# Kernel optimization log

Hardware: AMD Instinct MI355X
Metric: run time of the kernel (lower is better)

## Reference

```python
import math
import jax, jax.numpy as jnp
from jax import lax
import numpy as np

D_MODEL = 2048
BATCH = 2
SEQ = 4096
DEPTH = 1

GRID_W = 64
CTX_LEN = 256
N_ADA = 9
D_FF = 5632
SSM_WIDTH = 1024
SSM_GROUP = 16
SSM_GROUPS = SSM_WIDTH // SSM_GROUP
SSM_STATE = 64
RET_HEADS = 8
RET_DK = 128
RET_DV = 256
RET_QK_WIDTH = RET_HEADS * RET_DK
RET_V_WIDTH = RET_HEADS * RET_DV
RET_CHUNK = 128
ROPE_BASE = 10000.0
NORM_EPS = 1e-6
MIX_SPLITS = (SSM_WIDTH, RET_QK_WIDTH, RET_QK_WIDTH, RET_V_WIDTH, RET_V_WIDTH, D_MODEL, D_MODEL)
MIX_IN_WIDTH = sum(MIX_SPLITS)


def rmsnorm(h, g):
    hf = h.astype(jnp.float32)
    hf = hf * lax.rsqrt(jnp.mean(hf * hf, axis=-1, keepdims=True) + NORM_EPS)
    return (hf * g.astype(jnp.float32)).astype(h.dtype)


def head_rmsnorm(o):
    of = o.astype(jnp.float32)
    return of * lax.rsqrt(jnp.mean(of * of, axis=-1, keepdims=True) + NORM_EPS)


def ada_pre(h, ada, i, g):
    return rmsnorm(h, g) * (1.0 + ada[:, :, 3 * i + 1]) + ada[:, :, 3 * i]


def ada_post(h, out, ada, i, g, res_w):
    return (h + res_w * ada[:, :, 3 * i + 2] * rmsnorm(out, g)).astype(h.dtype)


def swiglu(h, w_in, w_out):
    gt, up = jnp.split(h @ w_in, 2, axis=-1)
    return (jax.nn.silu(gt) * up) @ w_out


def _flip(t, axis, rev):
    return jnp.flip(t, axis=axis) if rev else t


def rope_1d(t, pos):
    half = t.shape[-1] // 2
    inv = ROPE_BASE ** (-jnp.arange(half, dtype=jnp.float32) / half)
    ang = pos.astype(jnp.float32)[:, None] * inv
    cos = jnp.cos(ang).astype(t.dtype)
    sin = jnp.sin(ang).astype(t.dtype)
    t1, t2 = t[..., :half], t[..., half:]
    return jnp.concatenate([t1 * cos - t2 * sin, t1 * sin + t2 * cos], axis=-1)


def rope_2d(t, row, col):
    half = t.shape[-1] // 2
    return jnp.concatenate([rope_1d(t[..., :half], row), rope_1d(t[..., half:], col)], axis=-1)


def split_heads(t, dh):
    b, l, _ = t.shape
    return t.reshape(b, l, -1, dh).transpose(0, 2, 1, 3)


def merge_heads(o):
    b, h, l, dh = o.shape
    return o.transpose(0, 2, 1, 3).reshape(b, l, h * dh)


def complex_affine_combine(e1, e2):
    a1r, a1i, b1r, b1i = e1
    a2r, a2i, b2r, b2i = e2
    ar = a2r * a1r - a2i * a1i
    ai = a2r * a1i + a2i * a1r
    br = a2r * b1r - a2i * b1i + b2r
    bi = a2r * b1i + a2i * b1r + b2i
    return ar, ai, br, bi


def s5_scan(u, lam_re, lam_im, log_step, b_re, b_im, c_re, c_im, h0_re, h0_im, with_output):
    f32 = jnp.float32
    lam_re, lam_im = lam_re.astype(f32), lam_im.astype(f32)
    b_re, b_im = b_re.astype(f32), b_im.astype(f32)
    step = jnp.exp(log_step.astype(f32))[:, None]
    mag = jnp.exp(lam_re * step)
    a_re, a_im = mag * jnp.cos(lam_im * step), mag * jnp.sin(lam_im * step)
    den = lam_re * lam_re + lam_im * lam_im
    num_re, num_im = a_re - 1.0, a_im
    k_re = (num_re * lam_re + num_im * lam_im) / den
    k_im = (num_im * lam_re - num_re * lam_im) / den
    bb_re = k_re[..., None] * b_re - k_im[..., None] * b_im
    bb_im = k_re[..., None] * b_im + k_im[..., None] * b_re
    x_re = jnp.einsum('blgc,gpc->lbgp', u, bb_re)
    x_im = jnp.einsum('blgc,gpc->lbgp', u, bb_im)
    x_re = x_re.at[0].add(a_re * h0_re - a_im * h0_im)
    x_im = x_im.at[0].add(a_re * h0_im + a_im * h0_re)
    seq_len = u.shape[1]
    ar = jnp.broadcast_to(a_re, (seq_len, 1) + a_re.shape)
    ai = jnp.broadcast_to(a_im, (seq_len, 1) + a_im.shape)
    _, _, h_re, h_im = lax.associative_scan(complex_affine_combine, (ar, ai, x_re, x_im), axis=0)
    final = (h_re[-1], h_im[-1])
    if not with_output:
        return None, final
    y = (jnp.einsum('lbgp,gcp->blgc', h_re, c_re.astype(f32))
         - jnp.einsum('lbgp,gcp->blgc', h_im, c_im.astype(f32)))
    return y, final


def retention_chunked(q, k, v, log_gamma, s0, strict, with_output):
    b, h, seq_len, dk = k.shape
    dv = v.shape[-1]
    n = seq_len // RET_CHUNK
    kc = k.reshape(b, h, n, RET_CHUNK, dk)
    vc = v.reshape(b, h, n, RET_CHUNK, dv)
    pos = jnp.arange(RET_CHUNK, dtype=jnp.float32)
    lg = log_gamma[:, None]
    w_end = jnp.exp(lg * (RET_CHUNK - 1.0 - pos))
    kv = jnp.einsum('bhncd,bhnce->nbhde', kc * w_end[None, :, None, :, None], vc)
    g_chunk = jnp.exp(log_gamma * RET_CHUNK)[None, :, None, None]

    def step(s, inc):
        return g_chunk * s + inc, s

    s_final, s_in = lax.scan(step, s0, kv)
    if not with_output:
        return None, s_final
    qc = q.reshape(b, h, n, RET_CHUNK, dk)
    diff = pos[:, None] - pos[None, :]
    mask = diff > 0 if strict else diff >= 0
    decay = jnp.where(mask, jnp.exp(lg[:, :, None] * jnp.where(mask, diff, 0.0)), 0.0)
    scores = jnp.einsum('bhnid,bhnjd->bhnij', qc, kc) * decay[None, :, None]
    o = jnp.einsum('bhnij,bhnje->bhnie', scores, vc)
    w_in = jnp.exp(lg * (pos + 1.0))
    o = o + jnp.einsum('bhnid,nbhde->bhnie', qc * w_in[None, :, None, :, None], s_in)
    return o.reshape(b, h, seq_len, dv), s_final


def merge_branches(y_ssm, o_ret, g, gs, gr, ssm_glu_w, ret_w_proj, mix_w_out):
    a = jax.nn.gelu(y_ssm)
    ga, gb = jnp.split(a @ ssm_glu_w, 2, axis=-1)
    ssm_branch = ga * jax.nn.sigmoid(gb)
    ret_branch = (jax.nn.silu(g) * o_ret) @ ret_w_proj
    merged = jax.nn.sigmoid(gs) * ssm_branch + jax.nn.sigmoid(gr) * ret_branch
    return merged @ mix_w_out


def token_mixer(u_x, u_c, w_in, lam_re, lam_im, log_step, b_re, b_im, c_re, c_im, d_skip,
                glu_w, decay_logit, ret_w_proj, w_out, with_ctx_out):
    f32 = jnp.float32
    b, seq_len, _ = u_x.shape
    ctx_len = u_c.shape[1]
    dt = u_x.dtype
    rows = seq_len // GRID_W
    row = jnp.repeat(jnp.arange(rows, dtype=jnp.int32), GRID_W)
    col = jnp.tile(jnp.arange(GRID_W, dtype=jnp.int32), rows)
    cuts = [int(v) for v in np.cumsum(MIX_SPLITS)[:-1]]
    s_x, q_x, k_x, v_x, g_x, gs_x, gr_x = jnp.split(u_x @ w_in, cuts, axis=-1)
    s_c, q_c, k_c, v_c, g_c, gs_c, gr_c = jnp.split(u_c @ w_in, cuts, axis=-1)

    us_x = s_x.astype(f32).reshape(b, seq_len, SSM_GROUPS, SSM_GROUP)
    us_c = s_c.astype(f32).reshape(b, ctx_len, SSM_GROUPS, SSM_GROUP)
    dg = d_skip.astype(f32).reshape(SSM_GROUPS, SSM_GROUP)
    y_x = dg * us_x
    y_c = dg * us_c
    h_zero = jnp.zeros((b, SSM_GROUPS, SSM_STATE), f32)
    for d in range(2):
        rev = d == 1
        prm = (lam_re[d], lam_im[d], log_step[d], b_re[d], b_im[d], c_re[d], c_im[d])
        yc_d, (hc_re, hc_im) = s5_scan(_flip(us_c, 1, rev), *prm, h_zero, h_zero, with_ctx_out)
        yx_d, _ = s5_scan(_flip(us_x, 1, rev), *prm, hc_re, hc_im, True)
        y_x = y_x + _flip(yx_d, 1, rev)
        if with_ctx_out:
            y_c = y_c + _flip(yc_d, 1, rev)

    q_scale = RET_DK ** -0.5
    qx = rope_2d(split_heads(q_x, RET_DK), row, col) * q_scale
    kx = rope_2d(split_heads(k_x, RET_DK), row, col)
    vx = split_heads(v_x, RET_DV)
    qc = split_heads(q_c, RET_DK) * q_scale
    kc = split_heads(k_c, RET_DK)
    vc = split_heads(v_c, RET_DV)
    log_gamma = jax.nn.log_sigmoid(decay_logit.astype(f32))
    s_zero = jnp.zeros((b, RET_HEADS, RET_DK, RET_DV), f32)
    ox_dirs = []
    oc_dirs = []
    for d in range(2):
        rev = d == 1
        oc_d, s_ctx = retention_chunked(_flip(qc, 2, rev), _flip(kc, 2, rev), _flip(vc, 2, rev),
                                        log_gamma[d], s_zero, rev, with_ctx_out)
        ox_d, _ = retention_chunked(_flip(qx, 2, rev), _flip(kx, 2, rev), _flip(vx, 2, rev),
                                    log_gamma[d], s_ctx, rev, True)
        ox_dirs.append(_flip(ox_d, 2, rev))
        if with_ctx_out:
            oc_dirs.append(_flip(oc_d, 2, rev))
    o_x = merge_heads(head_rmsnorm(ox_dirs[0] + ox_dirs[1])).astype(dt)

    out_x = merge_branches(y_x.reshape(b, seq_len, SSM_WIDTH).astype(dt), o_x, g_x, gs_x, gr_x,
                           glu_w, ret_w_proj, w_out)
    if not with_ctx_out:
        return out_x, None
    o_c = merge_heads(head_rmsnorm(oc_dirs[0] + oc_dirs[1])).astype(dt)
    out_c = merge_branches(y_c.reshape(b, ctx_len, SSM_WIDTH).astype(dt), o_c, g_c, gs_c, gr_c,
                           glu_w, ret_w_proj, w_out)
    return out_x, out_c


def setup_inputs(seed: int = 0) -> dict:
    key = jax.random.key(seed)
    ks = jax.random.split(key, 24)
    f32 = jnp.float32
    G, P, H = SSM_GROUPS, SSM_STATE, RET_HEADS

    def normal(k, shape, scale):
        return jax.random.normal(k, shape, f32) * scale

    n_idx = jnp.arange(P, dtype=f32)
    heads = jnp.arange(H, dtype=f32)
    decay_base = jnp.log(2.0 ** (5.0 + heads) - 1.0)
    return {
        "x": normal(ks[0], (BATCH, SEQ, D_MODEL), 1.0),
        "c": normal(ks[1], (BATCH, D_MODEL), 1.0),
        "ctx": normal(ks[2], (BATCH, CTX_LEN, D_MODEL), 1.0),
        "c_ctx": normal(ks[3], (D_MODEL,), 1.0),
        "ada_w": normal(ks[4], (DEPTH, D_MODEL, N_ADA * D_MODEL), 0.5 * D_MODEL ** -0.5),
        "ada_b": normal(ks[5], (DEPTH, N_ADA * D_MODEL), 0.02),
        "norm_g": 1.0 + normal(ks[6], (DEPTH, 6, D_MODEL), 0.02),
        "ffn_w_in": normal(ks[7], (DEPTH, 2, D_MODEL, 2 * D_FF), D_MODEL ** -0.5),
        "ffn_w_out": normal(ks[8], (DEPTH, 2, D_FF, D_MODEL), D_FF ** -0.5),
        "mix_w_in": normal(ks[9], (DEPTH, D_MODEL, MIX_IN_WIDTH), D_MODEL ** -0.5),
        "ssm_lam_re": -0.5 + normal(ks[10], (DEPTH, 2, G, P), 0.01),
        "ssm_lam_im": math.pi * n_idx + normal(ks[11], (DEPTH, 2, G, P), 0.01),
        "ssm_log_step": jax.random.uniform(ks[12], (DEPTH, 2, G), f32, math.log(1e-3), math.log(1e-1)),
        "ssm_b_re": normal(ks[13], (DEPTH, 2, G, P, SSM_GROUP), (2 * SSM_GROUP) ** -0.5),
        "ssm_b_im": normal(ks[14], (DEPTH, 2, G, P, SSM_GROUP), (2 * SSM_GROUP) ** -0.5),
        "ssm_c_re": normal(ks[15], (DEPTH, 2, G, SSM_GROUP, P), P ** -0.5),
        "ssm_c_im": normal(ks[16], (DEPTH, 2, G, SSM_GROUP, P), P ** -0.5),
        "ssm_d": normal(ks[17], (DEPTH, SSM_WIDTH), 1.0),
        "ssm_glu_w": normal(ks[18], (DEPTH, SSM_WIDTH, 2 * D_MODEL), SSM_WIDTH ** -0.5),
        "ret_decay_logit": decay_base + normal(ks[19], (DEPTH, 2, H), 0.05),
        "ret_w_proj": normal(ks[20], (DEPTH, RET_V_WIDTH, D_MODEL), RET_V_WIDTH ** -0.5),
        "mix_w_out": normal(ks[21], (DEPTH, D_MODEL, D_MODEL), D_MODEL ** -0.5),
    }


def reference(x, c, ctx, c_ctx, ada_w, ada_b, norm_g, ffn_w_in, ffn_w_out, mix_w_in,
              ssm_lam_re, ssm_lam_im, ssm_log_step, ssm_b_re, ssm_b_im, ssm_c_re, ssm_c_im,
              ssm_d, ssm_glu_w, ret_decay_logit, ret_w_proj, mix_w_out):
# ... rest of the reference not shown
```

## Files before the change

kernel.hip:

```cpp
#include <hip/hip_runtime.h>
#include <cstdio>
#include <cstdint>

#define GAS __attribute__((address_space(1)))
#define LAS __attribute__((address_space(3)))
typedef unsigned short bf16;
typedef unsigned v4u __attribute__((ext_vector_type(4)));
typedef unsigned v2u __attribute__((ext_vector_type(2)));
typedef float f32x4 __attribute__((ext_vector_type(4)));
typedef float f32x2 __attribute__((ext_vector_type(2)));
typedef short bf16x8 __attribute__((ext_vector_type(8)));
typedef short bf16x4 __attribute__((ext_vector_type(4)));

constexpr int D = 2048, NB = 2, SEQ = 4096, MX = NB * SEQ, LC = 256, MC = NB * LC, MT = MX + MC;
constexpr int DFF = 5632, NFF = 2 * DFF, SW = 1024, NMIX = 11264, NH = 8, DK = 128, DV = 256, CH = 128, NCH = SEQ / CH;
constexpr int NADA = 9 * D;
constexpr float EPS = 1e-6f;
constexpr int NWAVES = 8;

constexpr size_t MiB = 1u << 20;
constexpr size_t WS_CTL = 0, CTL_ZERO_BYTES = 1 * MiB;
constexpr size_t WS_W1T = 1 * MiB, WS_W2T = 45 * MiB, WS_WMT = 67 * MiB, WS_WGT = 115 * MiB, WS_WPT = 123 * MiB, WS_WOT = 131 * MiB, WS_W3T = 139 * MiB, WS_W4T = 183 * MiB;
constexpr size_t WS_ABUF = 205 * MiB;
constexpr size_t WS_HBUF = 239 * MiB;
// ... 158 lines not shown
    for (;;) {
        const bool has_next = S.next(ui + 1, nxt);
        const char* nA = has_next ? nxt.A : cA; const char* nB = has_next ? nxt.B : cB;
        const int nt = cur.nt();
        for (int t = 0; t < nt; t += 2) {
            const bool last = (t == nt - 2);
            const char* a1 = cA + (size_t)(t + 1) * kstep;
            const char* a2 = last ? nA : cA + (size_t)(t + 2) * kstep; const char* b2 = last ? nB : cB + (size_t)(t + 2) * kstep;
            const char* a3 = a2 + kstep; const char* b3 = b2 + kstep;
            PG8_LDB(B0, 0, 0); PG8_LDB(B1, 0, 1); PG8_SCHED; PG8_LDA(At, 0, 0); PG8_STAGE(PG8_SA(1, 1), a1 + hstep, voffA);
            PG8_WAIT_V(8); PG8_WAIT_L(0); PG8_BAR; PG8_MMA(0, 0, At, B0); PG8_MMA(0, 1, At, B1); PG8_BAR; PG8_SCHED;
            PG8_LDA(At, 0, 1); PG8_STAGE(PG8_SB(0, 0), b2, voffB); PG8_STAGE(PG8_SB(0, 1), b2 + hstep, voffB); PG8_STAGE(PG8_SA(0, 0), a2, voffA);
            PG8_WAIT_V(8); PG8_WAIT_L(0); PG8_BAR; PG8_MMA(1, 0, At, B0); PG8_MMA(1, 1, At, B1); PG8_BAR; PG8_SCHED;
            PG8_LDB(B0, 1, 0); PG8_LDB(B1, 1, 1); PG8_SCHED; PG8_LDA(At, 1, 0); PG8_STAGE(PG8_SA(0, 1), a2 + hstep, voffA);
            PG8_WAIT_V(8); PG8_WAIT_L(0); PG8_BAR; PG8_MMA(0, 0, At, B0); PG8_MMA(0, 1, At, B1); PG8_BAR; PG8_SCHED;
            PG8_LDA(At, 1, 1); PG8_STAGE(PG8_SB(1, 0), b3, voffB); PG8_STAGE(PG8_SB(1, 1), b3 + hstep, voffB); PG8_STAGE(PG8_SA(1, 0), a3, voffA);
            PG8_WAIT_V(8); PG8_WAIT_L(0); PG8_BAR; PG8_MMA(1, 0, At, B0); PG8_MMA(1, 1, At, B1); PG8_BAR; PG8_SCHED;
        }
        if (wr == 0) PG8_BAR;
        if (!cur.cont()) E(acc, cur, wr, wc, fr, fq);
        if (!has_next) break;
        if (!cur.cont()) {
#pragma unroll
        for (int a = 0; a < 2; ++a)
#pragma unroll
            for (int b = 0; b < 2; ++b)
#pragma unroll
                for (int m = 0; m < 4; ++m)
#pragma unroll
                    for (int n = 0; n < 2; ++n) acc[a][b][m][n] = (f32x4){0.f, 0.f, 0.f, 0.f};
        }
        cur = nxt; cA = nA; cB = nB; ++ui;
        if (wr == 1) PG8_BAR;
    }
    PG8_WAIT_V(0);
    PG8_BAR;
#undef PG8_SA
#undef PG8_SB
#undef PG8_STAGE
#undef PG8_LDA
#undef PG8_LDB
#undef PG8_MMA
#undef PG8_WAIT_V
#undef PG8_WAIT_L
#undef PG8_BAR
#undef PG8_SCHED
}

struct GridOrder {
    const char* A; const char* B; size_t tstep; int nM, nN, nwg, G, c, nt;
    __device__ __forceinline__ void init(const void* A_, const void* B_, int K, int nM_, int nN_, int G_, int c_) { A = (const char*)A_; B = (const char*)B_; tstep = (size_t)BM * K * 2; nM = nM_; nN = nN_; nwg = nM * nN; G = G_; c = c_; nt = K / BK; }
    __device__ __forceinline__ bool next(int i, Unit& u) const {
        const long L = (long)i * G + c; if (L >= nwg) return false;
        const int wgid = xcd_remap((int)L, nwg);
        const int nig = 8 * nN, gid = wgid / nig, fm = gid * 8, gsz = (nM - fm) < 8 ? (nM - fm) : 8;
        const int pm = fm + ((wgid % nig) % gsz), pn = (wgid % nig) / gsz;
        u = make_unit(A + (size_t)pm * tstep, B + (size_t)pn * tstep, pm, pn, 0, nt, 0); return true;
    }
};
}

typedef f32x4 Acc[2][2][4][2];
struct EpiSwiGLU {
    bf16* Hid;
    __device__ __forceinline__ void operator()(const Acc& acc, const pg8::Unit& u, int wr, int wc, int fr0, int fq0) const {
        int fr = fr0, fq = fq0; asm volatile("" : "+v"(fr), "+v"(fq));
        const int row0 = u.pm() * 256 + wr * 64 + fr, col0 = u.pn() * 128 + wc * 32 + 8 * fq;
#pragma unroll
        for (int ai = 0; ai < 2; ++ai)
#pragma unroll
            for (int m = 0; m < 4; ++m) {
                float v[8];
#pragma unroll
                for (int n = 0; n < 2; ++n)
#pragma unroll
                    for (int j = 0; j < 4; ++j) v[4 * n + j] = fast_silu(acc[ai][0][m][n][j]) * acc[ai][1][m][n][j];
                v4u w; w.x = cvt_pk_bf16(v[0], v[1]); w.y = cvt_pk_bf16(v[2], v[3]); w.z = cvt_pk_bf16(v[4], v[5]); w.w = cvt_pk_bf16(v[6], v[7]);
                *(v4u*)(Hid + (size_t)(row0 + ai * 128 + m * 16) * DFF + col0) = w;
            }
    }
};
struct EpiO16 {
    bf16* C; int ldc;
    __device__ __forceinline__ void operator()(const Acc& acc, const pg8::Unit& u, int wr, int wc, int fr0, int fq0) const {
        int fr = fr0, fq = fq0; asm volatile("" : "+v"(fr), "+v"(fq));
        const int row0 = u.pm() * 256 + wr * 64 + fr, col0 = u.pn() * 256 + wc * 32 + 8 * fq;
#pragma unroll
        for (int ai = 0; ai < 2; ++ai)
#pragma unroll
            for (int m = 0; m < 4; ++m) { bf16* rowp = C + (size_t)(row0 + ai * 128 + m * 16) * ldc + col0;
#pragma unroll
                for (int bj = 0; bj < 2; ++bj) { const f32x4 a = acc[ai][bj][m][0], b = acc[ai][bj][m][1];
                    v4u w; w.x = cvt_pk_bf16(a[0], a[1]); w.y = cvt_pk_bf16(a[2], a[3]); w.z = cvt_pk_bf16(b[0], b[1]); w.w = cvt_pk_bf16(b[2], b[3]);
                    *(v4u*)(rowp + bj * 128) = w; } }
    }
};
struct EpiGLU {
    const bf16* SGS; bf16* out;
    __device__ __forceinline__ void operator()(const Acc& acc, const pg8::Unit& u, int wr, int wc, int fr0, int fq0) const {
        int fr = fr0, fq = fq0; asm volatile("" : "+v"(fr), "+v"(fq));
        const int row0 = u.pm() * 256 + wr * 64 + fr, col0 = u.pn() * 128 + wc * 32 + 8 * fq;
#pragma unroll
        for (int ai = 0; ai < 2; ++ai)
#pragma unroll
            for (int m = 0; m < 4; ++m) {
                const size_t off = (size_t)(row0 + ai * 128 + m * 16) * D + col0;
                const v4u s = *(const v4u*)(SGS + off);
// ... 29 lines not shown
#pragma unroll
                        for (int j = 0; j < 4; ++j) v[4 * n + j] = pp[4 * n + j] + sg[4 * n + j] * acc[ai][bj][m][n][j];
                    v4u w; w.x = cvt_pk_bf16(v[0], v[1]); w.y = cvt_pk_bf16(v[2], v[3]); w.z = cvt_pk_bf16(v[4], v[5]); w.w = cvt_pk_bf16(v[6], v[7]);
                    *(v4u*)(mg + off) = w;
                }
    }
};

constexpr int CTX_SPLIT = 4;
constexpr size_t WS_SLAB = WS_Q;
struct Ffn1DownOrder {
    const char* A; const char* B; int G, c;
    static constexpr int NBIG = (MX / 256) * (D / 256), NSMALL = (MC / 256) * (D / 256) * CTX_SPLIT;
    __device__ __forceinline__ bool next(int i, pg8::Unit& u) const {
        const long L = (long)i * G + c; if (L >= NBIG + NSMALL) return false;
        const size_t tstep = (size_t)256 * DFF * 2;
        int pm, pn, kind, nt; size_t koff;
        if (L < NBIG) { const int w = pg8::xcd_remap((int)L, NBIG); const int nig = 8 * 8, gid = w / nig, r = w % nig; pm = gid * 8 + (r & 7); pn = r >> 3; kind = 0; nt = DFF / 64; koff = 0; }
        else { const int w = (int)L - NBIG, sp = w & 3, t = w >> 2; pm = 32 + (t & 1); pn = t >> 1; kind = 1 + sp; nt = DFF / 64 / CTX_SPLIT; koff = (size_t)sp * (DFF / CTX_SPLIT) * 2; }
        u = pg8::make_unit(A + (size_t)pm * tstep + koff, B + (size_t)pn * tstep + koff, pm, pn, kind, nt, 0); return true;
    }
};
struct EpiFfn1Down {
    bf16* O; float* slab;
    __device__ __forceinline__ void operator()(const Acc& acc, const pg8::Unit& u, int wr, int wc, int fr0, int fq0) const {
        int fr = fr0, fq = fq0; asm volatile("" : "+v"(fr), "+v"(fq));
        const int row0 = u.pm() * 256 + wr * 64 + fr, col0 = u.pn() * 256 + wc * 32 + 8 * fq;
        if (u.kind() == 0) {
#pragma unroll
            for (int ai = 0; ai < 2; ++ai)
#pragma unroll
                for (int m = 0; m < 4; ++m) { bf16* rowp = O + (size_t)(row0 + ai * 128 + m * 16) * D + col0;
#pragma unroll
                    for (int bj = 0; bj < 2; ++bj) { const f32x4 a = acc[ai][bj][m][0], b = acc[ai][bj][m][1];
                        v4u w; w.x = cvt_pk_bf16(a[0], a[1]); w.y = cvt_pk_bf16(a[2], a[3]); w.z = cvt_pk_bf16(b[0], b[1]); w.w = cvt_pk_bf16(b[2], b[3]);
                        *(v4u*)(rowp + bj * 128) = w; } }
        } else {
            float* C = slab + (size_t)(u.kind() - 1) * MC * D - (size_t)MX * D;
#pragma unroll
            for (int ai = 0; ai < 2; ++ai)
#pragma unroll
                for (int m = 0; m < 4; ++m) { float* rowp = C + (size_t)(row0 + ai * 128 + m * 16) * D + col0;
#pragma unroll
                    for (int bj = 0; bj < 2; ++bj) { *(f32x4*)(rowp + bj * 128) = acc[ai][bj][m][0]; *(f32x4*)(rowp + bj * 128 + 4) = acc[ai][bj][m][1]; } }
        }
    }
};

enum { MK_S = 0, MK_Q = 1, MK_K = 2, MK_G = 3, MK_GS = 4, MK_GR = 5, MK_KT = 6, MK_VT = 7 };
struct EpiMix {
    unsigned char* ws;
    __device__ __forceinline__ void operator()(const Acc& acc, const pg8::Unit& u, int wr, int wc, int fr0, int fq0) const {
        int fr = fr0, fq = fq0; asm volatile("" : "+v"(fr), "+v"(fq));
        bf16* const US = (bf16*)(ws + WS_US); bf16* const Q = (bf16*)(ws + WS_Q); bf16* const QF = (bf16*)(ws + WS_QF); bf16* const QB = (bf16*)(ws + WS_QB); bf16* const KN = (bf16*)(ws + WS_K);
        bf16* const SG = (bf16*)(ws + WS_HBUF); bf16* const SGS = (bf16*)(ws + WS_HBUF + 32 * MiB); bf16* const SGR = (bf16*)(ws + WS_HBUF + 64 * MiB);
        bf16* const KFT = (bf16*)(ws + WS_KFT); bf16* const KBT = (bf16*)(ws + WS_KBT); bf16* const KFTC = (bf16*)(ws + WS_KFTC); bf16* const KBTC = (bf16*)(ws + WS_KBTC);
        bf16* const VT = (bf16*)(ws + WS_VT); bf16* const VTC = (bf16*)(ws + WS_VTC);
        const f32x2* const rope = (const f32x2*)(ws + WS_TAB + TAB_ROPE);
        const float* const lg2 = (const float*)(ws + WS_TAB + TAB_LG2);
        const int kind = u.kind();
        if (kind == MK_S) {
#pragma unroll
            for (int ai = 0; ai < 2; ++ai)
#pragma unroll
                for (int m = 0; m < 4; ++m) {
                    const int row = u.pm() * 256 + ai * 128 + wr * 64 + m * 16 + fr;
                    int b_, crow;
                    if (row < MX) { b_ = row >> 12; crow = (row & (SEQ - 1)) >> 4; } else { b_ = (row - MX) >> 8; crow = 256 + (((row - MX) & (LC - 1)) >> 4); }
                    const int s = row & 15;
#pragma unroll
                    for (int bj = 0; bj < 2; ++bj) {
                        const int ch = u.pn() * 256 + bj * 128 + wc * 32 + 8 * fq, g = ch >> 4, c0 = ch & 15;
                        const f32x4 a = acc[ai][bj][m][0], b = acc[ai][bj][m][1];
                        v4u w; w.x = cvt_pk_bf16(a[0], a[1]); w.y = cvt_pk_bf16(a[2], a[3]); w.z = cvt_pk_bf16(b[0], b[1]); w.w = cvt_pk_bf16(b[2], b[3]);
                        *(v4u*)(US + ((size_t)((b_ * 64 + g) * S5_ROWS + crow)) * 256 + s * 16 + c0) = w;
                    }
                }
        } else if (kind == MK_G || kind == MK_GS || kind == MK_GR) {
            bf16* dst = kind == MK_G ? SG : (kind == MK_GS ? SGS : SGR);
            const int row0 = u.pm() * 256 + wr * 64 + fr, col0 = u.pn() * 256 + wc * 32 + 8 * fq;
#pragma unroll
            for (int ai = 0; ai < 2; ++ai)
#pragma unroll
                for (int m = 0; m < 4; ++m)
#pragma unroll
                    for (int bj = 0; bj < 2; ++bj) {
                        float v[8];
#pragma unroll
                        for (int n = 0; n < 2; ++n)
#pragma unroll
                            for (int j = 0; j < 4; ++j) { const float x = acc[ai][bj][m][n][j]; const float s = fast_sigmoid(x); v[4 * n + j] = kind == MK_G ? x * s : s; }
                        v4u w; w.x = cvt_pk_bf16(v[0], v[1]); w.y = cvt_pk_bf16(v[2], v[3]); w.z = cvt_pk_bf16(v[4], v[5]); w.w = cvt_pk_bf16(v[6], v[7]);
                        *(v4u*)(dst + (size_t)(row0 + ai * 128 + m * 16) * D + col0 + bj * 128) = w;
                    }
        } else if (kind == MK_Q || kind == MK_K) {
            const int p = wc >> 1, i0 = 16 * (wc & 1) + 4 * fq;
            const int d0 = 64 * p + i0;
            const bool isctx = u.pm() >= 32;
            f32x4 cs0[8], cs1[8];
#pragma unroll
            for (int am = 0; am < 8; ++am) {
                const int row = u.pm() * 256 + (am >> 2) * 128 + wr * 64 + (am & 3) * 16 + fr;
                const int l = row & (SEQ - 1), pos = p ? (l & 63) : (l >> 6);
                if (!isctx) { cs0[am] = *(const f32x4*)(rope + pos * 32 + i0); cs1[am] = *(const f32x4*)(rope + pos * 32 + i0 + 2); }
                else { cs0[am] = (f32x4){1.f, 0.f, 1.f, 0.f}; cs1[am] = cs0[am]; }
            }
#pragma unroll
            for (int ai = 0; ai < 2; ++ai)
#pragma unroll
// ... 225 lines not shown
#pragma unroll
            for (int j = 0; j < 8; ++j) h[j] = *(const f32x4*)(hsrc + 256 * j + 4 * lane_); }
        else { const bf16* hsrc = (const bf16*)(F.ws + WS_STREAM) + (size_t)r * D;
#pragma unroll
            for (int j = 0; j < 8; ++j) { const v2u t = *(const v2u*)(hsrc + 256 * j + 4 * lane_); h[j] = (f32x4){bflo(t.x), bfhi(t.x), bflo(t.y), bfhi(t.y)}; } }
        if (MODE >= 1) {
            constexpr int ipost = MODE - 1;
            const float resw = (MODE == 2) ? 1.0f : 0.5f;
            f32x4 o[8]; float ss = 0.f;
#pragma unroll
            for (int j = 0; j < 8; ++j) {
                if (MODE == 1 && r >= MX) { const float* sl = (const float*)(F.ws + WS_SLAB) + (size_t)(r - MX) * D + 256 * j + 4 * lane_; f32x4 a = *(const f32x4*)sl;
#pragma unroll
                    for (int s = 1; s < CTX_SPLIT; ++s) a += *(const f32x4*)(sl + (size_t)s * MC * D);
                    o[j] = a; }
                else { const v2u t = *(const v2u*)(O + (size_t)r * D + 256 * j + 4 * lane_); o[j] = (f32x4){bflo(t.x), bfhi(t.x), bflo(t.y), bfhi(t.y)}; }
                ss += (o[j][0] * o[j][0] + o[j][1] * o[j][1]) + (o[j][2] * o[j][2] + o[j][3] * o[j][3]); }
            const float rstd = 1.0f / sqrtf(wave_sum(ss, lane_) * (1.0f / D) + EPS);
#pragma unroll
            for (int j = 0; j < 8; ++j) { const int c = 256 * j + 4 * lane_;
                const f32x4 gate = *(const f32x4*)(ada + (3 * ipost + 2) * D + c) + *(const f32x4*)(adab + (3 * ipost + 2) * D + c);
                const f32x4 g = *(const f32x4*)(ng + (2 * ipost + 1) * D + c);
                h[j] = h[j] + (resw * rstd) * (gate * (o[j] * g)); }
            if (r < MX) {
                if (MODE == 3) {
#pragma unroll
                    for (int j = 0; j < 8; ++j) *(f32x4*)(F.out + (size_t)r * D + 256 * j + 4 * lane_) = h[j];
                } else {
                    bf16* so = (bf16*)(F.ws + WS_STREAM) + (size_t)r * D;
#pragma unroll
                    for (int j = 0; j < 8; ++j) { v2u w; w.x = cvt_pk_bf16(h[j][0], h[j][1]); w.y = cvt_pk_bf16(h[j][2], h[j][3]); *(v2u*)(so + 256 * j + 4 * lane_) = w;
                        h[j] = (f32x4){bflo(w.x), bfhi(w.x), bflo(w.y), bfhi(w.y)}; }
                }
            }
        }
        if (MODE <= 2) {
            constexpr int ipre = MODE;
            float ss = 0.f;
#pragma unroll
            for (int j = 0; j < 8; ++j) ss += (h[j][0] * h[j][0] + h[j][1] * h[j][1]) + (h[j][2] * h[j][2] + h[j][3] * h[j][3]);
            const float rstd = 1.0f / sqrtf(wave_sum(ss, lane_) * (1.0f / D) + EPS);
#pragma unroll
            for (int j = 0; j < 8; ++j) { const int c = 256 * j + 4 * lane_;
                const f32x4 shift = *(const f32x4*)(ada + (3 * ipre) * D + c) + *(const f32x4*)(adab + (3 * ipre) * D + c);
                const f32x4 scale = *(const f32x4*)(ada + (3 * ipre + 1) * D + c) + *(const f32x4*)(adab + (3 * ipre + 1) * D + c);
                const f32x4 g = *(const f32x4*)(ng + (2 * ipre) * D + c);
                const f32x4 v = (h[j] * rstd) * g * (scale + 1.0f) + shift;
                v2u w; w.x = cvt_pk_bf16(v[0], v[1]); w.y = cvt_pk_bf16(v[2], v[3]);
                *(v2u*)(A + (size_t)r * D + c) = w; }
        }
    }
}

__device__ __forceinline__ void cpow_f(float ar, float ai, int k, float& pr, float& pi) {
    float rr = 1.f, ri = 0.f, br = ar, bi = ai;
#pragma unroll
    for (int bit = 0; bit < 5; ++bit) { if (k & (1 << bit)) { const float t = rr * br - ri * bi; ri = rr * bi + ri * br; rr = t; } const float t2 = br * br - bi * bi; bi = 2.f * br * bi; br = t2; }
    pr = rr; pi = ri;
}
__device__ __forceinline__ void s5_tables1(Frame& F, const Args& args) {
    int lane_ = lane_id(); asm volatile("" : "+v"(lane_));
    const int gt = (F.vcu * NWAVES + F.wave) * 64 + lane_, NT = F.G * NWAVES * 64;
    const f32x2* APW = (const f32x2*)(F.ws + WS_S5APOW);
    const float* BRF = (const float*)(F.ws + WS_S5BRF);
    const float* cre = FIN(15); const float* cim = FIN(16);
    float* KT = (float*)(F.ws + WS_S5KT); bf16* WE = (bf16*)(F.ws + WS_S5WE); bf16* WY2 = (bf16*)(F.ws + WS_S5WY2);
    for (int idx = gt; idx < 64 * 2 * 16 * 16 * 4; idx += NT) {
        const int c4 = idx & 3, c = (idx >> 2) & 15, k = (idx >> 6) & 15, dir = (idx >> 10) & 1, g = idx >> 11, dg = dir * 64 + g;
        const f32x2* ap = APW + (size_t)(dg * 17 + k) * 64; const float* cr = cre + (dg * 16 + c) * 64; const float* ci = cim + (dg * 16 + c) * 64;
        const float* br = BRF + (size_t)dg * 64 * 32 + c4 * 8;
        f32x4 acc = {0.f, 0.f, 0.f, 0.f};
#pragma unroll 8
        for (int p = 0; p < 64; ++p) {
            const f32x2 a = ap[p]; const float Cr = cr[p], Ci = ci[p], Gr = Cr * a[0] - Ci * a[1], Gi = Cr * a[1] + Ci * a[0];
            const f32x4 b0 = *(const f32x4*)(br + p * 32), b1 = *(const f32x4*)(br + p * 32 + 4);
            acc[0] += Gr * b0[0] - Gi * b0[1]; acc[1] += Gr * b0[2] - Gi * b0[3]; acc[2] += Gr * b1[0] - Gi * b1[1]; acc[3] += Gr * b1[2] - Gi * b1[3];
        }
        *(f32x4*)(KT + ((size_t)((g * 2 + dir) * 16 + k) * 16 + c) * 16 + c4 * 4) = acc;
    }
    for (int idx = gt; idx < 64 * 256 * 16; idx += NT) {
        const int s = idx & 15, r = (idx >> 4) & 255, g = idx >> 12, dir = r >> 7, part = (r >> 6) & 1, p = r & 63, dg = dir * 64 + g;
        const f32x2 a = APW[(size_t)(dg * 17 + (dir ? s : 15 - s)) * 64 + p]; const float pr = a[0], pi = a[1];
        const f32x4* b4 = (const f32x4*)(BRF + (size_t)(dg * 64 + p) * 32);
        float v[16];
#pragma unroll
        for (int j = 0; j < 8; ++j) { const f32x4 q = b4[j]; v[2 * j] = part ? (pr * q[1] + pi * q[0]) : (pr * q[0] - pi * q[1]); v[2 * j + 1] = part ? (pr * q[3] + pi * q[2]) : (pr * q[2] - pi * q[3]); }
        bf16* o = WE + ((size_t)(g * 256 + r)) * 256 + s * 16;
        v4u w0, w1; w0.x = pk2(v[0], v[1]); w0.y = pk2(v[2], v[3]); w0.z = pk2(v[4], v[5]); w0.w = pk2(v[6], v[7]); w1.x = pk2(v[8], v[9]); w1.y = pk2(v[10], v[11]); w1.z = pk2(v[12], v[13]); w1.w = pk2(v[14], v[15]);
        *(v4u*)o = w0; *(v4u*)(o + 8) = w1;
    }
    for (int idx = gt; idx < 64 * 256 * 32; idx += NT) {
        const int cb = idx & 31, row = (idx >> 5) & 255, g = idx >> 13, t = row >> 4, c = row & 15, col0 = 8 * cb, dir = col0 >> 7, part = (col0 >> 6) & 1, p0 = col0 & 63, dg = dir * 64 + g;
        const f32x2* ap = APW + (size_t)(dg * 17 + (dir ? 16 - t : t + 1)) * 64 + p0; const float* cr = cre + (dg * 16 + c) * 64 + p0; const float* ci = cim + (dg * 16 + c) * 64 + p0;
        float v[8];
#pragma unroll
        for (int j = 0; j < 8; ++j) { const f32x2 a = ap[j]; const float Cr = cr[j], Ci = ci[j]; v[j] = part ? -(Cr * a[1] + Ci * a[0]) : (Cr * a[0] - Ci * a[1]); }
        v4u w; w.x = pk2(v[0], v[1]); w.y = pk2(v[2], v[3]); w.z = pk2(v[4], v[5]); w.w = pk2(v[6], v[7]);
        *(v4u*)(WY2 + ((size_t)(g * 256 + row)) * 256 + col0) = w;
    }
}
__device__ __forceinline__ void s5_tables2(Frame& F, const Args& args) {
    int lane_ = lane_id(); asm volatile("" : "+v"(lane_));
    const int gt = (F.vcu * NWAVES + F.wave) * 64 + lane_, NT = F.G * NWAVES * 64;
    const float* KT = (const float*)(F.ws + WS_S5KT); bf16* WY1 = (bf16*)(F.ws + WS_S5WY1); const float* dskip = FIN(17);
    for (int idx = gt; idx < 64 * 256 * 16; idx += NT) {
        const int s = idx & 15, row = (idx >> 4) & 255, g = idx >> 12, t = row >> 4, c = row & 15;
        float v[16];
#pragma unroll
        for (int j = 0; j < 16; ++j) v[j] = 0.f;
        if (s <= t) { const f32x4* k4 = (const f32x4*)(KT + ((size_t)((g * 2 + 0) * 16 + (t - s)) * 16 + c) * 16);
#pragma unroll
            for (int j = 0; j < 4; ++j) { const f32x4 q = k4[j]; v[4 * j] += q[0]; v[4 * j + 1] += q[1]; v[4 * j + 2] += q[2]; v[4 * j + 3] += q[3]; } }
// ... 16 lines not shown
        u = pg8::make_unit(ZU + ((size_t)(bg * S5_ROWS + 256 * rt)) * 512, WE + (size_t)g * 256 * 512, bg, rt, 0, 4, 0); return true;
    }
};
struct EpiS5E {
    bf16* E;
    __device__ __forceinline__ void operator()(const Acc& acc, const pg8::Unit& u, int wr, int wc, int fr0, int fq0) const {
        int fr = fr0, fq = fq0; asm volatile("" : "+v"(fr), "+v"(fq));
#pragma unroll
        for (int ai = 0; ai < 2; ++ai)
#pragma unroll
            for (int m = 0; m < 4; ++m) {
                const int crow = 256 * u.pn() + ai * 128 + wr * 64 + m * 16 + fr;
                if (crow < S5_ROWS) {
#pragma unroll
                    for (int bj = 0; bj < 2; ++bj) {
                        const f32x4 a = acc[ai][bj][m][0], b = acc[ai][bj][m][1];
                        v4u w; w.x = cvt_pk_bf16(a[0], a[1]); w.y = cvt_pk_bf16(a[2], a[3]); w.z = cvt_pk_bf16(b[0], b[1]); w.w = cvt_pk_bf16(b[2], b[3]);
                        *(v4u*)(E + ((size_t)(u.pm() * S5_ROWS + crow)) * 256 + bj * 128 + wc * 32 + 8 * fq) = w;
                    }
                }
            }
    }
};
struct S5YOrder {
    const char* ZU; const char* ZH; const char* WY1; const char* WY2; int G, c;
    __device__ __forceinline__ bool next(int i, pg8::Unit& u) const {
        const int bg = (i >> 1) * G + c, seg = i & 1; if (bg >= NB * 64) return false;
        const int g = bg & 63;
        const char* a = seg == 0 ? ZU + ((size_t)(bg * S5_ROWS)) * 512 : ZH + ((size_t)(bg * 256)) * 512;
        const char* b = (seg == 0 ? WY1 : WY2) + (size_t)g * 256 * 512;
        u = pg8::make_unit(a, b, bg, 0, 0, 4, seg == 0 ? 1 : 0); return true;
    }
};
struct EpiS5Y {
    bf16* AGLU;
    __device__ __forceinline__ void operator()(const Acc& acc, const pg8::Unit& u, int wr, int wc, int fr0, int fq0) const {
        int fr = fr0, fq = fq0; asm volatile("" : "+v"(fr), "+v"(fq));
        const int b_ = u.pm() >> 6, g = u.pm() & 63;
#pragma unroll
        for (int ai = 0; ai < 2; ++ai)
#pragma unroll
            for (int m = 0; m < 4; ++m) {
                const int chunk = ai * 128 + wr * 64 + m * 16 + fr;
#pragma unroll
                for (int bj = 0; bj < 2; ++bj) {
                    const int cc = bj * 128 + wc * 32 + 8 * fq, t = cc >> 4, c0 = cc & 15;
                    const f32x4 a = acc[ai][bj][m][0], b = acc[ai][bj][m][1];
                    v4u w; w.x = cvt_pk_bf16(gelu_tanh(a[0]), gelu_tanh(a[1])); w.y = cvt_pk_bf16(gelu_tanh(a[2]), gelu_tanh(a[3])); w.z = cvt_pk_bf16(gelu_tanh(b[0]), gelu_tanh(b[1])); w.w = cvt_pk_bf16(gelu_tanh(b[2]), gelu_tanh(b[3]));
                    *(v4u*)(AGLU + ((size_t)(b_ * SEQ + chunk * 16 + t)) * SW + 16 * g + c0) = w;
                }
            }
    }
};
__device__ __forceinline__ void s5_scan_unit(Frame& F, int bg, int dir, int tid) {
    const bf16* E = (const bf16*)(F.ws + WS_S5E); bf16* ZH = (bf16*)(F.ws + WS_S5ZH);
    LAS bf16* EL = (LAS bf16*)F.lds;
    for (int i = tid; i < S5_ROWS * 16; i += NWAVES * 64) { const int row = i >> 4, ck = i & 15; *(LAS v4u*)(EL + row * 128 + ck * 8) = *(const v4u*)(E + ((size_t)(bg * S5_ROWS + row)) * 256 + dir * 128 + ck * 8); }
    __syncthreads();
    if (tid < 64) {
        const int p = tid, g = bg & 63;
        float ar = ((const float*)(F.ws + WS_TAB + TAB_AR))[(dir * 64 + g) * 64 + p], ai = ((const float*)(F.ws + WS_TAB + TAB_AI))[(dir * 64 + g) * 64 + p];
#pragma unroll
        for (int k = 0; k < 4; ++k) { const float nr = ar * ar - ai * ai, ni = 2.f * ar * ai; ar = nr; ai = ni; }
        float hr = 0.f, hi = 0.f;
#pragma unroll 8
        for (int k = 0; k < S5_ROWS; ++k) {
            const int row = dir ? (S5_ROWS - 1 - k) : (k < 16 ? 256 + k : k - 16);
            const float er = bflo((unsigned)EL[row * 128 + p]), ei = bflo((unsigned)EL[row * 128 + 64 + p]);
            EL[row * 128 + p] = (bf16)f2bf(hr); EL[row * 128 + 64 + p] = (bf16)f2bf(hi);
            const float nr = ar * hr - ai * hi + er, ni = ar * hi + ai * hr + ei; hr = nr; hi = ni;
        }
    }
    __syncthreads();
    for (int i = tid; i < 256 * 16; i += NWAVES * 64) { const int row = i >> 4, ck = i & 15; *(v4u*)(ZH + ((size_t)(bg * 256 + row)) * 256 + dir * 128 + ck * 8) = *(const LAS v4u*)(EL + row * 128 + ck * 8); }
    __syncthreads();
}

constexpr int RS_PITCH = 136;
constexpr int RS_BUF = (128 + 32) * RS_PITCH * 2;
__device__ __forceinline__ void phase_rstate(Frame& F) {
    const bf16* KNL = (const bf16*)(F.ws + WS_K); const bf16* KNC = (const bf16*)(F.ws + WS_KFTC);
    const bf16* VT = (const bf16*)(F.ws + WS_VT); const bf16* VTC = (const bf16*)(F.ws + WS_VTC);
    bf16* SIN = (bf16*)(F.ws + WS_OBUF);
    const float* lg2 = (const float*)(F.ws + WS_TAB + TAB_LG2);
    const int lane0 = lane_id();
    const int w = F.wave;
    for (int unit = F.vcu; unit < NB * NH * 2 * 8; unit += F.G) {
        int lane = lane0; asm volatile("" : "+v"(lane));
        const int tid = w * 64 + lane, fr = lane & 15, fq = lane >> 4;
        const int sl = unit & 7, dir = (unit >> 3) & 1, h = (unit >> 4) & 7, b = unit >> 7;
        const float gC = __builtin_amdgcn_exp2f((float)CH * lg2[dir * 8 + h]);
        const int bh = b * NH + h;
        const bf16* kT = KNL; const bf16* kTc = KNC;
        const int prow = tid >> 4, pc = tid & 15;
        float kw[4];
#pragma unroll
        for (int i_ = 0; i_ < 4; ++i_) { const int j = prow + 32 * i_; kw[i_] = __builtin_amdgcn_exp2f((float)(dir ? j : CH - 1 - j) * lg2[dir * 8 + h]); }
        f32x4 st[2] = {{0.f, 0.f, 0.f, 0.f}, {0.f, 0.f, 0.f, 0.f}};
#define RS_ISSUE(k, R) do { if ((k) < 34) { const bf16* kb_; const bf16* vb_; int ls_; \
            if ((k) < 2) { const int cc_ = dir ? (1 - (k)) : (k); ls_ = LC; kb_ = kTc + (size_t)(b * LC + cc_ * CH) * 1024 + h * DK; vb_ = VTC + (size_t)(bh * DV + 32 * sl) * LC + cc_ * CH; } \
            else { const int n_ = dir ? (33 - (k)) : ((k) - 2); ls_ = SEQ; kb_ = kT + (size_t)(b * SEQ + n_ * CH) * 1024 + h * DK; vb_ = VT + (size_t)(bh * DV + 32 * sl) * SEQ + n_ * CH; } \
            _Pragma("unroll") for (int i_ = 0; i_ < 4; ++i_) R[i_] = *(const v4u*)(kb_ + (size_t)(prow + 32 * i_) * 1024 + pc * 8);     \
            R[4] = *(const v4u*)(vb_ + (size_t)prow * ls_ + pc * 8); } } while (0)
#define RS_STEP(k, R) do { LAS bf16* buf_ = (LAS bf16*)(F.lds + ((k) & 1) * RS_BUF); \
            _Pragma("unroll") for (int i_ = 0; i_ < 4; ++i_) { const v4u r_ = R[i_]; const float w_ = kw[i_]; v4u s_; \
                s_.x = cvt_pk_bf16(bflo(r_.x) * w_, bfhi(r_.x) * w_); s_.y = cvt_pk_bf16(bflo(r_.y) * w_, bfhi(r_.y) * w_); s_.z = cvt_pk_bf16(bflo(r_.z) * w_, bfhi(r_.z) * w_); s_.w = cvt_pk_bf16(bflo(r_.w) * w_, bfhi(r_.w) * w_); \
                *(LAS v4u*)(buf_ + (prow + 32 * i_) * RS_PITCH + pc * 8) = s_; } \
            *(LAS v4u*)(buf_ + (128 + prow) * RS_PITCH + pc * 8) = R[4]; } while (0)
#define RS_COMP(k) do { const LAS bf16* buf_ = (const LAS bf16*)(F.lds + ((k) & 1) * RS_BUF); \
            const int n_ = (k) < 2 ? -1 : (dir ? (33 - (k)) : ((k) - 2)); \
            if (n_ >= 0) { _Pragma("unroll") for (int et = 0; et < 2; ++et) { v2u o; o.x = cvt_pk_bf16(st[et][0], st[et][1]); o.y = cvt_pk_bf16(st[et][2], st[et][3]); \
                *(v2u*)(SIN + ((((size_t)(bh * 2 + dir) * NCH + n_) * DV + 32 * sl + 16 * et + fr) * DK + 16 * w + 4 * fq)) = o; } } \
            bf16x8 kf_[4];                         \
            { const unsigned ta_ = (unsigned)(size_t)buf_ + (unsigned)((8 * fq + (fr >> 2)) * (RS_PITCH * 2) + (16 * w + 4 * (fr & 3)) * 2); v2u t0_, t1_, t2_, t3_, t4_, t5_, t6_, t7_; \
              asm volatile("ds_read_b64_tr_b16 %0, %8\n\tds_read_b64_tr_b16 %1, %8 offset:1088\n\tds_read_b64_tr_b16 %2, %8 offset:8704\n\tds_read_b64_tr_b16 %3, %8 offset:9792\n\t" \
                           "ds_read_b64_tr_b16 %4, %8 offset:17408\n\tds_read_b64_tr_b16 %5, %8 offset:18496\n\tds_read_b64_tr_b16 %6, %8 offset:26112\n\tds_read_b64_tr_b16 %7, %8 offset:27200\n\ts_waitcnt lgkmcnt(0)" \
                           : "=&v"(t0_), "=&v"(t1_), "=&v"(t2_), "=&v"(t3_), "=&v"(t4_), "=&v"(t5_), "=&v"(t6_), "=&v"(t7_) : "v"(ta_) : "memory"); \
              kf_[0] = __builtin_bit_cast(bf16x8, (v4u){t0_.x, t0_.y, t1_.x, t1_.y}); kf_[1] = __builtin_bit_cast(bf16x8, (v4u){t2_.x, t2_.y, t3_.x, t3_.y}); \
              kf_[2] = __builtin_bit_cast(bf16x8, (v4u){t4_.x, t4_.y, t5_.x, t5_.y}); kf_[3] = __builtin_bit_cast(bf16x8, (v4u){t6_.x, t6_.y, t7_.x, t7_.y}); } \
            _Pragma("unroll") for (int et = 0; et < 2; ++et) { f32x4 kv = {0.f, 0.f, 0.f, 0.f}; \
                _Pragma("unroll") for (int ks = 0; ks < 4; ++ks) { const bf16x8 vf_ = *(const LAS bf16x8*)(buf_ + (128 + 16 * et + fr) * RS_PITCH + 32 * ks + 8 * fq); kv = __builtin_amdgcn_mfma_f32_16x16x32_bf16(kf_[ks], vf_, kv, 0, 0, 0); } \
                st[et] = st[et] * gC + kv; } } while (0)
        v4u RA[5], RB[5], RC[5];
        RS_ISSUE(0, RA); RS_ISSUE(1, RB);
        for (int k = 0; k < 34; k += 3) {
            RS_ISSUE(k + 2, RC);
            RS_STEP(k, RA); __syncthreads(); RS_COMP(k);
// ... 165 lines not shown
    {
        Ffn1DownOrder S{(const char*)(ws + WS_HBUF), (const char*)(ws + WS_W2T), G, cid};
        EpiFfn1Down E{(bf16*)(ws + WS_OBUF), (float*)(ws + WS_SLAB)};
        pg8::gemm_phase(F.lds, DFF, S, E, F.wave);
    }
    if (G == 256 && cid >= 256 - CV_G2_CUS) conv_range(F, 1, CV_L1_G1, CV_L1_G1 + CV_L1_G2, (cid - (256 - CV_G2_CUS)) * NWAVES + F.wave, CV_G2_CUS * NWAVES);
#if NREP(3) > 1
    {
        pg8::GridOrder S; S.init(ws + WS_HBUF, ws + WS_W2T, DFF, MT / 256, D / 256, G, cid);
        EpiO16 E{(bf16*)(ws + WS_OBUF), D};
        pg8::gemm_phase(F.lds, DFF, S, E, F.wave);
    }
#endif
#endif
    GRID_BAR();
#if PH(4)
    phase_rows<1>(F, args);
    s5_tables2(F, args);
#endif
    GRID_BAR();
#if PH(5)
    {
        MixOrder S{(const char*)(ws + WS_ABUF), (const char*)(ws + WS_WMT), G, cid};
        EpiMix E{ws};
        pg8::gemm_phase(F.lds, D, S, E, F.wave);
    }
    if (G == 256 && cid >= 256 - CV_G3_CUS) conv_range(F, 2, 0, CV_L2_G3, (cid - (256 - CV_G3_CUS)) * NWAVES + F.wave, CV_G3_CUS * NWAVES);
#if NREP(5) > 1
    {
        MixOrder S{(const char*)(ws + WS_ABUF), (const char*)(ws + WS_WMT), G, cid};
        EpiMix E{ws};
        pg8::gemm_phase(F.lds, D, S, E, F.wave);
    }
#endif
#endif
    GRID_BAR();
#if PH(6)
    phase_rstate(F);
#if NREP(6) > 1
    phase_rstate(F);
#endif
#endif
#if PH(7)
    {
        S5EOrder S{(const char*)(ws + WS_US), (const char*)(ws + WS_S5WE), G, cid};
        EpiS5E E{(bf16*)(ws + WS_S5E)};
        pg8::gemm_phase(F.lds, 256, S, E, F.wave);
    }
#endif
    GRID_BAR();
#if PH(8)
    {
        int tid_ = F.wave * 64 + lane_id(); asm volatile("" : "+v"(tid_));
        for (int bg = cid; bg < NB * 64; bg += G) { s5_scan_unit(F, bg, 0, tid_); s5_scan_unit(F, bg, 1, tid_); }
        asm volatile("s_waitcnt vmcnt(0)" ::: "memory"); __syncthreads();
        S5YOrder S{(const char*)(ws + WS_US), (const char*)(ws + WS_S5ZH), (const char*)(ws + WS_S5WY1), (const char*)(ws + WS_S5WY2), G, cid};
        EpiS5Y E{(bf16*)(ws + WS_AGLU)};
        pg8::gemm_phase(F.lds, 256, S, E, F.wave);
    }
    phase_rout(F, cid);
#endif
    GRID_BAR();
#if PH(9)
    {
        pg8::GridOrder S; S.init(ws + WS_AGLU, ws + WS_WGT, SW, MX / 256, 2 * D / 256, G, cid);
        EpiGLU E{(const bf16*)(ws + WS_HBUF + 32 * MiB), (bf16*)(ws + WS_Q)};
        pg8::gemm_phase(F.lds, SW, S, E, F.wave);
    }
#if NREP(9) > 1
    {
        pg8::GridOrder S; S.init(ws + WS_AGLU, ws + WS_WGT, SW, MX / 256, 2 * D / 256, G, cid);
        EpiGLU E{(const bf16*)(ws + WS_HBUF + 32 * MiB), (bf16*)(ws + WS_Q)};
        pg8::gemm_phase(F.lds, SW, S, E, F.wave);
    }
#endif
#endif
    GRID_BAR();
#if PH(10)
    {
        pg8::GridOrder S; S.init(ws + WS_HBUF, ws + WS_WPT, D, MX / 256, D / 256, G, cid);
        EpiMerge E{(const bf16*)(ws + WS_HBUF + 64 * MiB), (bf16*)(ws + WS_Q)};
        pg8::gemm_phase(F.lds, D, S, E, F.wave);
    }
#if NREP(10) > 1
    {
        pg8::GridOrder S; S.init(ws + WS_HBUF, ws + WS_WPT, D, MX / 256, D / 256, G, cid);
        EpiMerge E{(const bf16*)(ws + WS_HBUF + 64 * MiB), (bf16*)(ws + WS_Q)};
        pg8::gemm_phase(F.lds, D, S, E, F.wave);
    }
#endif
#endif
    GRID_BAR();
#if PH(11)
    {
        pg8::GridOrder S; S.init(ws + WS_Q, ws + WS_WOT, D, MX / 256, D / 256, G, cid);
        EpiO16 E{(bf16*)(ws + WS_OBUF), D};
        pg8::gemm_phase(F.lds, D, S, E, F.wave);
    }
#if NREP(11) > 1
    {
        pg8::GridOrder S; S.init(ws + WS_Q, ws + WS_WOT, D, MX / 256, D / 256, G, cid);
        EpiO16 E{(bf16*)(ws + WS_OBUF), D};
        pg8::gemm_phase(F.lds, D, S, E, F.wave);
    }
#endif
#endif
    GRID_BAR();
// ... 65 lines not shown
```

Baseline: 1.891 ms.

## Scan both S5 directions concurrently per group and remap GEMM tile order

The S5 scan now loads the full E block (both directions) into LDS once per batch-group and runs the forward and backward recurrences in parallel on two waves, batching LDS reads and writes in groups of 16 rows. This replaces two sequential single-wave scans with two load/store passes each. Separately, the GEMM grid order gets a new XCD remapping that interleaves tiles within 64-tile blocks, aimed at better L2 locality. The remaining edits delete unused pointers and a dead helper.

```diff
diff --git a/kernel.hip b/kernel.hip
--- a/kernel.hip
+++ b/kernel.hip
@@ -234,7 +234,13 @@
     __device__ __forceinline__ void init(const void* A_, const void* B_, int K, int nM_, int nN_, int G_, int c_) { A = (const char*)A_; B = (const char*)B_; tstep = (size_t)BM * K * 2; nM = nM_; nN = nN_; nwg = nM * nN; G = G_; c = c_; nt = K / BK; }
     __device__ __forceinline__ bool next(int i, Unit& u) const {
         const long L = (long)i * G + c; if (L >= nwg) return false;
-        const int wgid = xcd_remap((int)L, nwg);
+        int wgid;
+        if ((nwg & 63) == 0 && (nM & 7) == 0) {
+            const int q = nwg >> 3, xcd = (int)L & 7, off = (int)L >> 3, blk = off >> 6;
+            int o2 = off;
+            if (blk < (q >> 6)) { const int rem = off & 63, half = rem >> 5, j = rem & 31; o2 = (blk << 6) + ((j >> 2) << 3) + half * 4 + (j & 3); }
+            wgid = xcd * q + o2;
+        } else wgid = xcd_remap((int)L, nwg);
         const int nig = 8 * nN, gid = wgid / nig, fm = gid * 8, gsz = (nM - fm) < 8 ? (nM - fm) : 8;
         const int pm = fm + ((wgid % nig) % gsz), pn = (wgid % nig) / gsz;
         u = make_unit(A + (size_t)pm * tstep, B + (size_t)pn * tstep, pm, pn, 0, nt, 0); return true;
@@ -370,9 +376,9 @@
     unsigned char* ws;
     __device__ __forceinline__ void operator()(const Acc& acc, const pg8::Unit& u, int wr, int wc, int fr0, int fq0) const {
         int fr = fr0, fq = fq0; asm volatile("" : "+v"(fr), "+v"(fq));
-        bf16* const US = (bf16*)(ws + WS_US); bf16* const Q = (bf16*)(ws + WS_Q); bf16* const QF = (bf16*)(ws + WS_QF); bf16* const QB = (bf16*)(ws + WS_QB); bf16* const KN = (bf16*)(ws + WS_K);
+        bf16* const US = (bf16*)(ws + WS_US); bf16* const Q = (bf16*)(ws + WS_Q); bf16* const KN = (bf16*)(ws + WS_K);
         bf16* const SG = (bf16*)(ws + WS_HBUF); bf16* const SGS = (bf16*)(ws + WS_HBUF + 32 * MiB); bf16* const SGR = (bf16*)(ws + WS_HBUF + 64 * MiB);
-        bf16* const KFT = (bf16*)(ws + WS_KFT); bf16* const KBT = (bf16*)(ws + WS_KBT); bf16* const KFTC = (bf16*)(ws + WS_KFTC); bf16* const KBTC = (bf16*)(ws + WS_KBTC);
+        bf16* const KFTC = (bf16*)(ws + WS_KFTC);
         bf16* const VT = (bf16*)(ws + WS_VT); bf16* const VTC = (bf16*)(ws + WS_VTC);
         const f32x2* const rope = (const f32x2*)(ws + WS_TAB + TAB_ROPE);
         const float* const lg2 = (const float*)(ws + WS_TAB + TAB_LG2);
@@ -704,12 +710,6 @@
     }
 }
 
-__device__ __forceinline__ void cpow_f(float ar, float ai, int k, float& pr, float& pi) {
-    float rr = 1.f, ri = 0.f, br = ar, bi = ai;
-#pragma unroll
-    for (int bit = 0; bit < 5; ++bit) { if (k & (1 << bit)) { const float t = rr * br - ri * bi; ri = rr * bi + ri * br; rr = t; } const float t2 = br * br - bi * bi; bi = 2.f * br * bi; br = t2; }
-    pr = rr; pi = ri;
-}
 __device__ __forceinline__ void s5_tables1(Frame& F, const Args& args) {
     int lane_ = lane_id(); asm volatile("" : "+v"(lane_));
     const int gt = (F.vcu * NWAVES + F.wave) * 64 + lane_, NT = F.G * NWAVES * 64;
@@ -832,27 +832,36 @@
             }
     }
 };
-__device__ __forceinline__ void s5_scan_unit(Frame& F, int bg, int dir, int tid) {
+__device__ __forceinline__ void s5_scan_bg(Frame& F, int bg, int tid) {
     const bf16* E = (const bf16*)(F.ws + WS_S5E); bf16* ZH = (bf16*)(F.ws + WS_S5ZH);
     LAS bf16* EL = (LAS bf16*)F.lds;
-    for (int i = tid; i < S5_ROWS * 16; i += NWAVES * 64) { const int row = i >> 4, ck = i & 15; *(LAS v4u*)(EL + row * 128 + ck * 8) = *(const v4u*)(E + ((size_t)(bg * S5_ROWS + row)) * 256 + dir * 128 + ck * 8); }
+    { v4u ev[17];
+      static_assert(S5_ROWS * 32 == 17 * NWAVES * 64, "E block pieces");
+#pragma unroll
+      for (int k = 0; k < 17; ++k) ev[k] = *(const v4u*)(E + (size_t)bg * S5_ROWS * 256 + (size_t)(tid + k * NWAVES * 64) * 8);
+#pragma unroll
+      for (int k = 0; k < 17; ++k) *(LAS v4u*)(EL + (tid + k * NWAVES * 64) * 8) = ev[k]; }
     __syncthreads();
-    if (tid < 64) {
-        const int p = tid, g = bg & 63;
+    if (tid < 128) {
+        const int dir = tid >> 6, p = tid & 63, g = bg & 63;
         float ar = ((const float*)(F.ws + WS_TAB + TAB_AR))[(dir * 64 + g) * 64 + p], ai = ((const float*)(F.ws + WS_TAB + TAB_AI))[(dir * 64 + g) * 64 + p];
 #pragma unroll
         for (int k = 0; k < 4; ++k) { const float nr = ar * ar - ai * ai, ni = 2.f * ar * ai; ar = nr; ai = ni; }
+        LAS bf16* col = EL + dir * 128 + p;
         float hr = 0.f, hi = 0.f;
-#pragma unroll 8
-        for (int k = 0; k < S5_ROWS; ++k) {
-            const int row = dir ? (S5_ROWS - 1 - k) : (k < 16 ? 256 + k : k - 16);
-            const float er = bflo((unsigned)EL[row * 128 + p]), ei = bflo((unsigned)EL[row * 128 + 64 + p]);
-            EL[row * 128 + p] = (bf16)f2bf(hr); EL[row * 128 + 64 + p] = (bf16)f2bf(hi);
-            const float nr = ar * hr - ai * hi + er, ni = ar * hi + ai * hr + ei; hr = nr; hi = ni;
+        for (int k0 = 0; k0 < S5_ROWS; k0 += 16) {
+            float er[16], ei[16], orr[16], oi[16];
+#pragma unroll
+            for (int j = 0; j < 16; ++j) { const int k = k0 + j, row = dir ? (S5_ROWS - 1 - k) : (k < 16 ? 256 + k : k - 16); er[j] = bflo((unsigned)col[row * 256]); ei[j] = bflo((unsigned)col[row * 256 + 64]); }
+#pragma unroll
+            for (int j = 0; j < 16; ++j) { orr[j] = hr; oi[j] = hi; const float nr = ar * hr - ai * hi + er[j], ni = ar * hi + ai * hr + ei[j]; hr = nr; hi = ni; }
+#pragma unroll
+            for (int j = 0; j < 16; ++j) { const int k = k0 + j, row = dir ? (S5_ROWS - 1 - k) : (k < 16 ? 256 + k : k - 16); col[row * 256] = (bf16)f2bf(orr[j]); col[row * 256 + 64] = (bf16)f2bf(oi[j]); }
         }
     }
     __syncthreads();
-    for (int i = tid; i < 256 * 16; i += NWAVES * 64) { const int row = i >> 4, ck = i & 15; *(v4u*)(ZH + ((size_t)(bg * 256 + row)) * 256 + dir * 128 + ck * 8) = *(const LAS v4u*)(EL + row * 128 + ck * 8); }
+#pragma unroll
+    for (int k = 0; k < 16; ++k) { const int i = tid + k * NWAVES * 64; *(v4u*)(ZH + (size_t)bg * 256 * 256 + (size_t)i * 8) = *(const LAS v4u*)(EL + i * 8); }
     __syncthreads();
 }
 
@@ -1124,7 +1133,7 @@
 #if PH(8)
     {
         int tid_ = F.wave * 64 + lane_id(); asm volatile("" : "+v"(tid_));
-        for (int bg = cid; bg < NB * 64; bg += G) { s5_scan_unit(F, bg, 0, tid_); s5_scan_unit(F, bg, 1, tid_); }
+        for (int bg = cid; bg < NB * 64; bg += G) s5_scan_bg(F, bg, tid_);
         asm volatile("s_waitcnt vmcnt(0)" ::: "memory"); __syncthreads();
         S5YOrder S{(const char*)(ws + WS_US), (const char*)(ws + WS_S5ZH), (const char*)(ws + WS_S5WY1), (const char*)(ws + WS_S5WY2), G, cid};
         EpiS5Y E{(bf16*)(ws + WS_AGLU)};
```

New measurement: 1.881 ms. About the same (-0.6%).
